# Optimization experiments

Measured on AMD Instinct MI355X. Metric: run time of the kernel, lower is better.

## Reference

```python
import jax, jax.numpy as jnp
from jax import lax
import numpy as np

D_MODEL = 1024
BATCH = 32
SEQ = 2048
DEPTH = 2

CHUNK = 64
N_META = 16
EPS = 1e-6
ROPE_BASE = 10000.0

RET_HEADS = D_MODEL // 256
RET_DK = 128
RET_DV = 128
HG_HEADS = D_MODEL // 256
HG_DK = 128
HG_DV = 128
RW_HEADS = D_MODEL // 128
RW_HD = 64
RW_DECAY_LORA = 64
RW_AAA_LORA = 64
RW_GATE_LORA = 128
RW_LNX_EPS = 64e-5
GDN_HEADS = D_MODEL // 256
GDN_DK = 128
GDN_DV = 128
GDN_CONV = 4
D_FF = 128 * ((8 * D_MODEL // 3 + 127) // 128)
FFN_CONV = 3

RET_KW = RET_HEADS * RET_DK
RET_VW = RET_HEADS * RET_DV
HG_KW = HG_HEADS * HG_DK
HG_VW = HG_HEADS * HG_DV
RW_W = RW_HEADS * RW_HD
GDN_KW = GDN_HEADS * GDN_DK
GDN_VW = GDN_HEADS * GDN_DV

EVEN_SPLITS = (RET_KW, RET_KW, RET_VW, RET_VW, HG_KW, HG_KW, HG_VW, HG_VW)
EVEN_IN = sum(EVEN_SPLITS)
EVEN_MIX = RET_VW + HG_VW
RW_SPLITS = (RW_W, RW_W, RW_W, RW_DECAY_LORA, RW_AAA_LORA, RW_GATE_LORA)
RW_IN = sum(RW_SPLITS)
GDN_CONV_CH = 2 * GDN_KW + GDN_VW
GDN_REST = (GDN_VW, GDN_HEADS, GDN_HEADS)
GDN_IN = GDN_CONV_CH + sum(GDN_REST)
ODD_IN = RW_IN + GDN_IN
ODD_MIX = RW_W + GDN_VW

N_EVEN = (DEPTH + 1) // 2
N_ODD = DEPTH // 2


F32 = jnp.float32


def split_cols(p, sizes):
    return jnp.split(p, [int(c) for c in np.cumsum(sizes)[:-1]], axis=-1)


def rmsnorm(x, g):
    xf = x.astype(F32)
    y = xf * lax.rsqrt(jnp.mean(xf * xf, axis=-1, keepdims=True) + EPS)
    return (y * g.astype(F32)).astype(x.dtype)


def head_layernorm(x, eps):
    xf = x.astype(F32)
    xc = xf - jnp.mean(xf, axis=-1, keepdims=True)
    return xc * lax.rsqrt(jnp.mean(xc * xc, axis=-1, keepdims=True) + eps)


def l2norm(x):
    xf = x.astype(F32)
    return xf * lax.rsqrt(jnp.sum(xf * xf, axis=-1, keepdims=True) + EPS)


def token_shift(t):
    return jnp.pad(t[:, :-1], ((0, 0), (1, 0), (0, 0)))


def causal_dwconv(t, w):
    k_taps = w.shape[0]
    l = t.shape[1]
    tp = jnp.pad(t, ((0, 0), (k_taps - 1, 0), (0, 0)))
    y = tp[:, 0:l] * w[0]
    for j in range(1, k_taps):
        y = y + tp[:, j:j + l] * w[j]
    return y


def rotary(t, pos):
    half = t.shape[-1] // 2
    inv = ROPE_BASE ** (-jnp.arange(half, dtype=F32) / half)
    ang = pos.astype(F32)[:, None] * inv[None, :]
    cos = jnp.cos(ang)[None, :, None, :]
    sin = jnp.sin(ang)[None, :, None, :]
    t1 = t[..., :half].astype(F32)
    t2 = t[..., half:].astype(F32)
    return jnp.concatenate([t1 * cos - t2 * sin, t1 * sin + t2 * cos], axis=-1)


def to_chunks(t):
    b, l, h, d = t.shape
    pad = (-l) % CHUNK
    t = jnp.pad(t.astype(F32), ((0, 0), (pad, 0), (0, 0), (0, 0)))
    n = (l + pad) // CHUNK
    return t.reshape(b, n, CHUNK, h, d).transpose(1, 0, 3, 2, 4)


def from_chunks(t, l):
    n, b, h, c, d = t.shape
    return t.transpose(1, 0, 3, 2, 4).reshape(b, n * c, h, d)[:, n * c - l:]


def retention_chunkwise(q, k, v):
    b, l, h, dk = q.shape
    dv = v.shape[-1]
    log_gamma = jnp.log1p(-jnp.exp2(-5.0 - jnp.arange(h, dtype=F32)))
    idx = jnp.arange(CHUNK, dtype=F32)
    diff = idx[:, None] - idx[None, :]
    intra = jnp.where(diff >= 0, jnp.exp(log_gamma[:, None, None] * jnp.maximum(diff, 0.0)), 0.0)
    q_dec = jnp.exp(log_gamma[:, None] * (idx + 1.0))[..., None]
    k_dec = jnp.exp(log_gamma[:, None] * (CHUNK - 1.0 - idx))[..., None]
    s_dec = jnp.exp(log_gamma * CHUNK)[:, None, None]

    def step(s, inp):
        qi, ki, vi = inp
        att = jnp.einsum('bhid,bhjd->bhij', qi, ki) * intra
        o = jnp.einsum('bhij,bhjv->bhiv', att, vi) + jnp.einsum('bhid,bhdv->bhiv', qi * q_dec, s)
        s = s * s_dec + jnp.einsum('bhjd,bhjv->bhdv', ki * k_dec, vi)
        return s, o

    s0 = jnp.zeros((b, h, dk, dv), F32)
    _, o = lax.scan(step, s0, (to_chunks(q), to_chunks(k), to_chunks(v)))
    return from_chunks(o, l)


def hgrn2_chunkwise(q, k, v, log_f):
    b, l, h, dk = q.shape
    dv = v.shape[-1]
    causal = jnp.tril(jnp.ones((CHUNK, CHUNK), bool))[:, :, None]

    def step(s, inp):
        qi, ki, vi, lfi = inp
        cb = jnp.cumsum(lfi, axis=2)
        rel = jnp.exp(jnp.where(causal, cb[:, :, :, None, :] - cb[:, :, None, :, :], -jnp.inf))
        att = jnp.einsum('bhid,bhjd,bhijd->bhij', qi, ki, rel)
        o = jnp.einsum('bhij,bhjv->bhiv', att, vi) + jnp.einsum('bhid,bhdv->bhiv', qi * jnp.exp(cb), s)
        last = cb[:, :, -1:, :]
        s = s * jnp.exp(last)[:, :, 0, :, None] + jnp.einsum('bhjd,bhjv->bhdv', ki * jnp.exp(last - cb), vi)
        return s, o

    s0 = jnp.zeros((b, h, dk, dv), F32)
    _, o = lax.scan(step, s0, (to_chunks(q), to_chunks(k), to_chunks(v), to_chunks(log_f)))
    return from_chunks(o, l)


def gated_delta_chunkwise(q, k, v, g, beta):
    b, l, h, dk = q.shape
    dv = v.shape[-1]
    qc, kc, vc = to_chunks(q), to_chunks(k), to_chunks(v)
    gc = to_chunks(g[..., None])[..., 0]
    bc = to_chunks(beta[..., None])[..., 0]
    cg = jnp.cumsum(gc, axis=-1)
    incl = jnp.tril(jnp.ones((CHUNK, CHUNK), bool))
    strict = jnp.tril(jnp.ones((CHUNK, CHUNK), bool), -1)
    decay_in = jnp.exp(jnp.where(incl, cg[..., :, None] - cg[..., None, :], -jnp.inf))
    kk = jnp.einsum('nbhid,nbhjd->nbhij', kc, kc)
    m = jnp.eye(CHUNK, dtype=F32) + jnp.where(strict, bc[..., :, None] * kk * decay_in, 0.0)
    rhs = jnp.concatenate([bc[..., None] * vc, bc[..., None] * kc * jnp.exp(cg)[..., None]], axis=-1)
    sol = lax.linalg.triangular_solve(m, rhs, left_side=True, lower=True, unit_diagonal=True)
    u, w = sol[..., :dv], sol[..., dv:]
    qk = jnp.einsum('nbhid,nbhjd->nbhij', qc, kc) * decay_in
    q_in = qc * jnp.exp(cg)[..., None]
    k_out = kc * jnp.exp(cg[..., -1:] - cg)[..., None]
    s_dec = jnp.exp(cg[..., -1])[..., None, None]

    def step(s, inp):
        q_i, k_i, u_i, w_i, qk_i, sd_i = inp
        v_new = u_i - jnp.einsum('bhcd,bhdv->bhcv', w_i, s)
        o = jnp.einsum('bhcd,bhdv->bhcv', q_i, s) + jnp.einsum('bhij,bhjv->bhiv', qk_i, v_new)
        s = s * sd_i + jnp.einsum('bhcd,bhcv->bhdv', k_i, v_new)
        return s, o

    s0 = jnp.zeros((b, h, dk, dv), F32)
    _, o = lax.scan(step, s0, (q_in, k_out, u, w, qk, s_dec))
    return from_chunks(o, l)


def rwkv7_scan(r, w, k, v, a, bb):
    bsz, l, h, d = r.shape

    def step(s, inp):
        rt, wt, kt, vt, at, bt = inp
        sa = jnp.einsum('bhvk,bhk->bhv', s, at)
        s = s * wt[:, :, None, :] + sa[..., None] * bt[:, :, None, :] + vt[..., None] * kt[:, :, None, :]
        return s, jnp.einsum('bhvk,bhk->bhv', s, rt)

    tm = lambda t: jnp.swapaxes(t.astype(F32), 0, 1)
    s0 = jnp.zeros((bsz, h, d, d), F32)
    _, y = lax.scan(step, s0, tuple(tm(t) for t in (r, w, k, v, a, bb)))
    return jnp.swapaxes(y, 0, 1)


def even_mixer(u, w_in, w_out, lb, hg_gain, pos):
    bsz, l, _ = u.shape
    p = u @ w_in
    qa, ka, va, ga, qb, fb, ib, gb = split_cols(p, EVEN_SPLITS)
    hs = lambda t, h: t.reshape(bsz, l, h, -1)
    qa = rotary(hs(qa, RET_HEADS), pos)
    ka = rotary(hs(ka, RET_HEADS), pos) * (RET_DK ** -0.5)
    oa = retention_chunkwise(qa, ka, hs(va, RET_HEADS))
    oa = head_layernorm(oa, EPS) * jax.nn.silu(hs(ga, RET_HEADS).astype(F32))
    fb32 = fb.astype(F32)
    lb32 = lb.astype(F32)
    log_f = jnp.log(lb32 + (1.0 - lb32) * jax.nn.sigmoid(fb32))
    kb = (1.0 - lb32) * jax.nn.sigmoid(-fb32)
    ob = hgrn2_chunkwise(hs(qb, HG_HEADS), hs(kb, HG_HEADS), hs(ib, HG_HEADS), hs(log_f, HG_HEADS))
    ob = rmsnorm(ob, hg_gain.reshape(HG_HEADS, HG_DV)) * jax.nn.silu(hs(gb, HG_HEADS).astype(F32))
    y = jnp.concatenate([oa.reshape(bsz, l, RET_VW), ob.reshape(bsz, l, HG_VW)], axis=-1).astype(u.dtype)
    return y @ w_out


def odd_mixer(u, w_in, w_out, rw_mu, rw_w0, rw_w2, rw_a0, rw_a2, rw_g2, rw_kk_scale, rw_ka_scale,
              rw_rk, rw_lnx_w, rw_lnx_b, gdn_conv_w, gdn_a_log, gdn_dt_bias, gdn_norm_gain):
    bsz, l, _ = u.shape
    p = u @ w_in
    pc, pd = p[..., :RW_IN], p[..., RW_IN:]
    pc = pc + (token_shift(pc) - pc) * rw_mu
    r, k, v, w_lo, a_lo, g_lo = split_cols(pc, RW_SPLITS)
    rh = lambda t: t.reshape(bsz, l, RW_HEADS, RW_HD)
    log_w = -jax.nn.softplus(-(rw_w0 + jnp.tanh(w_lo) @ rw_w2).astype(F32)) - 0.5
    decay = jnp.exp(-jnp.exp(log_w))
    a = jax.nn.sigmoid((rw_a0 + a_lo @ rw_a2).astype(F32))
    gate = jax.nn.sigmoid(g_lo) @ rw_g2
    kk = l2norm(rh(k * rw_kk_scale))
    k = k.astype(F32) * (1.0 + (a - 1.0) * rw_ka_scale.astype(F32))
    r_h, k_h, v_h, a_h = rh(r.astype(F32)), rh(k), rh(v.astype(F32)), rh(a)
    y = rwkv7_scan(r_h, rh(decay), k_h, v_h, -kk, kk * a_h)
    y = head_layernorm(y, RW_LNX_EPS) * rw_lnx_w.reshape(RW_HEADS, RW_HD) + rw_lnx_b.reshape(RW_HEADS, RW_HD)
    y = y + jnp.sum(r_h * k_h * rw_rk, axis=-1, keepdims=True) * v_h
    y_c = y.reshape(bsz, l, RW_W) * gate
    qkv = jax.nn.silu(causal_dwconv(pd[..., :GDN_CONV_CH], gdn_conv_w))
    qd, kd, vd = split_cols(qkv, (GDN_KW, GDN_KW, GDN_VW))
    og, al, be = split_cols(pd[..., GDN_CONV_CH:], GDN_REST)
    gh = lambda t: t.reshape(bsz, l, GDN_HEADS, -1)
    qd = l2norm(gh(qd)) * (GDN_DK ** -0.5)
    kd = l2norm(gh(kd))
    g_log = -jnp.exp(gdn_a_log.astype(F32)) * jax.nn.softplus((al + gdn_dt_bias).astype(F32))
    beta = jax.nn.sigmoid(be.astype(F32))
    o = gated_delta_chunkwise(qd, kd, gh(vd), g_log, beta)
    o = rmsnorm(o, gdn_norm_gain) * jax.nn.silu(gh(og).astype(F32))
    y_d = o.reshape(bsz, l, GDN_VW)
# ... rest of the reference not shown
```

## Files before the change

kernel.hip:

```cpp
#include <hip/hip_runtime.h>
#include <hip/hip_cooperative_groups.h>
#include <cstdio>
namespace cg = cooperative_groups;

#define LAS __attribute__((address_space(3)))
typedef unsigned short bf16_t;
typedef short bf16x8 __attribute__((ext_vector_type(8)));
typedef float f32x4 __attribute__((ext_vector_type(4)));
typedef unsigned u32x4 __attribute__((ext_vector_type(4)));
typedef unsigned u32x2 __attribute__((ext_vector_type(2)));

constexpr int NB = 32, SEQ = 2048, NMETA = 16, L = 2064, D = 1024, M = NB * L;
constexpr int DFF = 2816, DFF2 = 5632;
constexpr int PW = 4096;
constexpr int ODD_IN = 3848;
constexpr int SLAB = 33024;
constexpr int MHEAD = 65536;
constexpr float EPS = 1e-6f;

constexpr size_t WS_H = 0;
constexpr size_t WS_A1 = WS_H + (size_t)M * D * 4;
constexpr size_t WS_BIG = WS_A1 + (size_t)M * D * 2;
constexpr size_t BIG_ZUP = 0, BIG_ACT = (size_t)SLAB * DFF2 * 2;
constexpr size_t BIG_BYTES = BIG_ACT + (size_t)SLAB * DFF * 2;
constexpr size_t WS_WB = WS_BIG + BIG_BYTES;
constexpr size_t WB_INE = 0, WB_OUTE = WB_INE + (size_t)4096 * 1024 * 2, WB_INO = WB_OUTE + (size_t)1024 * 1024 * 2, WB_OUTO = WB_INO + (size_t)4096 * 1024 * 2;
constexpr size_t WB_UP0 = WB_OUTO + (size_t)1024 * 1024 * 2, WB_UP1 = WB_UP0 + (size_t)DFF2 * 1024 * 2, WB_DN0 = WB_UP1 + (size_t)DFF2 * 1024 * 2, WB_DN1 = WB_DN0 + (size_t)1024 * DFF * 2;
constexpr size_t WS_BAR = WS_WB + WB_DN1 + (size_t)1024 * DFF * 2;
constexpr size_t WS_END = WS_BAR + 16384;
static_assert(BIG_BYTES >= (size_t)M * PW * 2, "BIG holds the projection");

constexpr int LDS_BYTES = 131072 + 4096;

struct Params { const float* in[28]; float* out; unsigned char* ws; int ph_lo, ph_hi; };

__device__ __forceinline__ float bf2f(bf16_t v) { return __uint_as_float(((unsigned)v) << 16); }
typedef __bf16 bf16x2_t __attribute__((ext_vector_type(2)));
typedef float f32x2_t __attribute__((ext_vector_type(2)));
__device__ __forceinline__ unsigned cvt_pk_bf16(float lo, float hi) { const f32x2_t f = {lo, hi}; const bf16x2_t v = __builtin_convertvector(f, bf16x2_t); return __builtin_bit_cast(unsigned, v); }
__device__ __forceinline__ bf16_t f2bf(float f) { return (bf16_t)(cvt_pk_bf16(f, 0.f) & 0xffffu); }
__device__ __forceinline__ float sigmoidf_(float x) { return __builtin_amdgcn_rcpf(1.0f + __expf(-x)); }
__device__ __forceinline__ float siluf_(float x) { return x * sigmoidf_(x); }
__device__ __forceinline__ float softplusf_(float x) { return fmaxf(x, 0.f) + __logf(1.0f + __expf(-fabsf(x))); }
__device__ __forceinline__ int otid() { int t = threadIdx.x; asm volatile("" : "+v"(t)); return t; }
__device__ __forceinline__ int obid() { int b = blockIdx.x; asm volatile("" : "+s"(b)); return b; }
template <int CTRL> __device__ __forceinline__ float dppf(float x) { return __int_as_float(__builtin_amdgcn_update_dpp(0, __float_as_int(x), CTRL, 0xF, 0xF, true)); }
__device__ __forceinline__ float allreduce8(float x) { x += dppf<0xB1>(x); x += dppf<0x4E>(x); x += dppf<0x141>(x); return x; }
__device__ __forceinline__ float allreduce16(float x) { x = allreduce8(x); x += dppf<0x140>(x); return x; }
__device__ __forceinline__ float wave_sum(float x) {
    x = allreduce16(x);
    const int xi = __float_as_int(x);
    const float r0 = __int_as_float(__builtin_amdgcn_readlane(xi, 0)), r1 = __int_as_float(__builtin_amdgcn_readlane(xi, 16));
    const float r2 = __int_as_float(__builtin_amdgcn_readlane(xi, 32)), r3 = __int_as_float(__builtin_amdgcn_readlane(xi, 48));
    return (r0 + r1) + (r2 + r3);
}

namespace pg8 {
constexpr int BM = 256, BK = 64, HALF = 128, HTB = HALF * BK * 2, STAGE_BYTES = 8 * HTB, NXCD = 8, WGM = 8;
__host__ __device__ __forceinline__ int lds_byte(int r, int c) { const int st = (r >> 4) * 2 + (c >> 5), rr = r & 15, cc = c & 31, ob = rr * 64 + cc * 2; return st * 1024 + (ob ^ (((ob >> 9) & 1) << 5)); }
__host__ __device__ __forceinline__ void stage_rc(int b, int& R, int& C) { const int st = b / 1024, sb = b % 1024, swz = sb ^ (((sb >> 9) & 1) << 5); R = (st >> 1) * 16 + swz / 64; C = (st & 1) * 32 + (swz % 64) / 2; }
__host__ __device__ __forceinline__ int perm32(int rho) { const int n = rho >> 4, i = rho & 15; return 8 * (i >> 2) + 4 * n + (i & 3); }
struct Unit { int pm, pn; };
struct Gemm { const bf16_t* A; const bf16_t* Bt; int M, N, K; };
struct StaticOrder {
    int nM, nN, nwg, G, c;
    __device__ void init(int M_, int N_, int G_, int c_) { nM = M_ / BM; nN = N_ / BM; nwg = nM * nN; G = G_; c = c_; }
    __device__ bool next(int i, Unit& u) const {
        const long Lx = (long)i * G + c; if (Lx >= nwg) return false;
        int wgid = (int)Lx; { const int q = nwg / NXCD, r = nwg % NXCD, xcd = wgid % NXCD, off = wgid / NXCD; wgid = (xcd < r ? xcd * (q + 1) : r * (q + 1) + (xcd - r) * q) + off; }
        const int nig = WGM * nN, gid = wgid / nig, fm = gid * WGM, gsz = (nM - fm) < WGM ? (nM - fm) : WGM;
        u.pm = fm + ((wgid % nig) % gsz); u.pn = (wgid % nig) / gsz; return true;
    }
};
struct EpiBf16 {
    bf16_t* O; int ldc; int mode; const float* cw; const float* cb; bf16_t* halo; LAS float* wlds;
    __device__ __forceinline__ void operator()(const f32x4 (&acc)[2][2][4][2], const Unit& u, int wr, int wc, int fr, int fq) const {
        if (mode == 0) {
            const int row0 = u.pm * BM + wr * 64 + fr; const int col0 = u.pn * BM + wc * 32 + 8 * fq;
#pragma unroll
            for (int ai = 0; ai < 2; ++ai)
#pragma unroll
                for (int m = 0; m < 4; ++m) { bf16_t* rowp = O + (size_t)(row0 + ai * HALF + m * 16) * ldc + col0;
#pragma unroll
                    for (int bj = 0; bj < 2; ++bj) { const f32x4 v0 = acc[ai][bj][m][0], v1 = acc[ai][bj][m][1];
                        u32x4 w; w.x = cvt_pk_bf16(v0[0], v0[1]); w.y = cvt_pk_bf16(v0[2], v0[3]); w.z = cvt_pk_bf16(v1[0], v1[1]); w.w = cvt_pk_bf16(v1[2], v1[3]);
                        *(u32x4*)(rowp + bj * HALF) = w; } }
            return;
        }
        const int ch0 = u.pn * 128 + wc * 32 + 8 * fq;
        const bool l15 = (fr == 15), l14 = (fr >= 14);
        LAS float* wsc = wlds + ((wr * 4 + wc) * 4 + fq) * 32;
        {
            f32x4 t[8];
#pragma unroll
            for (int j = 0; j < 3; ++j) { t[j] = *(const f32x4*)(cw + j * DFF2 + ch0 + 4); t[3 + j] = *(const f32x4*)(cw + j * DFF2 + DFF + ch0 + 4); }
            t[6] = *(const f32x4*)(cb + ch0 + 4); t[7] = *(const f32x4*)(cb + DFF + ch0 + 4);
#pragma unroll
            for (int j = 0; j < 8; ++j) *(LAS f32x4*)(wsc + 4 * j) = t[j];
        }
#pragma unroll
        for (int n = 0; n < 2; ++n) {
            float wg[3][4], wv[3][4], bg[4], bv[4];
            if (n == 0) {
// ... 377 lines not shown
            }
            PC[c2_ * 128 + d_] = Pc;
            u32x4 u0, u1;
            u0.x = cvt_pk_bf16(kt[0] * Pc, kt[1] * Pc); u0.y = cvt_pk_bf16(kt[2] * Pc, kt[3] * Pc); u0.z = cvt_pk_bf16(kt[4] * Pc, kt[5] * Pc); u0.w = cvt_pk_bf16(kt[6] * Pc, kt[7] * Pc);
            u1.x = cvt_pk_bf16(kt[8] * Pc, kt[9] * Pc); u1.y = cvt_pk_bf16(kt[10] * Pc, kt[11] * Pc); u1.z = cvt_pk_bf16(kt[12] * Pc, kt[13] * Pc); u1.w = cvt_pk_bf16(kt[14] * Pc, kt[15] * Pc);
            *(u32x4*)(KhT + (c2_ * 128 + d_) * 16) = u0; *(u32x4*)(KhT + (c2_ * 128 + d_) * 16 + 8) = u1;
        } else {
            float vv[16];
#pragma unroll
            for (int i = 0; i < 16; ++i) {
                const int t = c2_ * 16 + i; const bf16_t* rr = raw + t * RP;
                vv[i] = bf2f(rr[256 + d_]);
                Gt[t * 128 + d_] = siluf_(bf2f(rr[384 + d_]));
            }
            u32x4 u0, u1;
            u0.x = cvt_pk_bf16(vv[0], vv[1]); u0.y = cvt_pk_bf16(vv[2], vv[3]); u0.z = cvt_pk_bf16(vv[4], vv[5]); u0.w = cvt_pk_bf16(vv[6], vv[7]);
            u1.x = cvt_pk_bf16(vv[8], vv[9]); u1.y = cvt_pk_bf16(vv[10], vv[11]); u1.z = cvt_pk_bf16(vv[12], vv[13]); u1.w = cvt_pk_bf16(vv[14], vv[15]);
            *(u32x4*)(VT + (c2_ * 128 + d_) * 16) = u0; *(u32x4*)(VT + (c2_ * 128 + d_) * 16 + 8) = u1;
        }
        __syncthreads();
        for (int c2 = 0; c2 < 2; ++c2) {
            if (c2 * 16 >= ns) break;
            const bf16_t* qrow = Qt + (c2 * 16 + fn) * QP; const bf16_t* krow = Kt + (c2 * 16 + fn) * QP;
            f32x4 at4 = {0.f, 0.f, 0.f, 0.f};
#pragma unroll
            for (int ks = 0; ks < 4; ++ks) at4 = __builtin_amdgcn_mfma_f32_16x16x32_bf16(*(const bf16x8*)(krow + ks * 32 + g * 8), *(const bf16x8*)(qrow + ks * 32 + g * 8), at4, 0, 0, 0);
            u32x4 ua; ua.x = cvt_pk_bf16((4 * g + 0 <= fn) ? at4[0] : 0.f, (4 * g + 1 <= fn) ? at4[1] : 0.f); ua.y = cvt_pk_bf16((4 * g + 2 <= fn) ? at4[2] : 0.f, (4 * g + 3 <= fn) ? at4[3] : 0.f); ua.z = 0u; ua.w = 0u;
            const u32x2 vlo = *(const u32x2*)(VT + (c2 * 128 + vs + fn) * 16 + 4 * g);
            u32x4 uv; uv.x = vlo.x; uv.y = vlo.y; uv.z = 0u; uv.w = 0u;
            const bf16x8 vb = __builtin_bit_cast(bf16x8, uv);
            f32x4 oacc = __builtin_amdgcn_mfma_f32_16x16x32_bf16(__builtin_bit_cast(bf16x8, ua), vb, (f32x4){0.f, 0.f, 0.f, 0.f}, 0, 0, 0);
#pragma unroll
            for (int ks = 0; ks < 4; ++ks) {
                const u32x2 qa = *(const u32x2*)(qrow + (2 * ks) * 16 + 4 * g), qb = *(const u32x2*)(qrow + (2 * ks + 1) * 16 + 4 * g);
                u32x4 uq; uq.x = qa.x; uq.y = qa.y; uq.z = qb.x; uq.w = qb.y;
                u32x4 us; us.x = cvt_pk_bf16(S[2 * ks][0], S[2 * ks][1]); us.y = cvt_pk_bf16(S[2 * ks][2], S[2 * ks][3]); us.z = cvt_pk_bf16(S[2 * ks + 1][0], S[2 * ks + 1][1]); us.w = cvt_pk_bf16(S[2 * ks + 1][2], S[2 * ks + 1][3]);
                oacc = __builtin_amdgcn_mfma_f32_16x16x32_bf16(__builtin_bit_cast(bf16x8, uq), __builtin_bit_cast(bf16x8, us), oacc, 0, 0, 0);
            }
#pragma unroll
            for (int jj = 0; jj < 4; ++jj) O[(c2 * 16 + 4 * g + jj) * 128 + vs + fn] = oacc[jj];
#pragma unroll
            for (int T = 0; T < 8; ++T) {
                const float4 pc4 = *(const float4*)(PC + c2 * 128 + T * 16 + 4 * g);
                const u32x2 kh = *(const u32x2*)(KhT + (c2 * 128 + T * 16 + fn) * 16 + 4 * g);
                u32x4 uk; uk.x = kh.x; uk.y = kh.y; uk.z = 0u; uk.w = 0u;
                f32x4 sc = S[T]; sc[0] *= pc4.x; sc[1] *= pc4.y; sc[2] *= pc4.z; sc[3] *= pc4.w;
                S[T] = __builtin_amdgcn_mfma_f32_16x16x32_bf16(__builtin_bit_cast(bf16x8, uk), vb, sc, 0, 0, 0);
            }
        }
        if (more) raw_store<PPR, NROW, NLD>(rg, raw, tid);
        __syncthreads();
        for (int t = w; t < ns; t += 8) {
            const size_t row = brow + t0 + t;
            const float2 o2 = *(const float2*)(O + t * 128 + lane * 2);
            const float2 g2 = *(const float2*)(Gt + t * 128 + lane * 2);
            const int v = lane * 2;
            if (!HG) {
                const float mean = wave_sum(o2.x + o2.y) * (1.0f / 128.0f);
                const float x0 = o2.x - mean, x1 = o2.y - mean;
                const float var = wave_sum(x0 * x0 + x1 * x1) * (1.0f / 128.0f);
                const float rs = rsqrtf(var + EPS);
                *(unsigned*)(Y + row * D + h * 128 + v) = cvt_pk_bf16(x0 * rs * g2.x, x1 * rs * g2.y);
            } else {
                const float ms = wave_sum(o2.x * o2.x + o2.y * o2.y) * (1.0f / 128.0f);
                const float rs = rsqrtf(ms + EPS);
                *(unsigned*)(Y + row * D + 512 + h * 128 + v) = cvt_pk_bf16(o2.x * rs * hgn.x * g2.x, o2.y * rs * hgn.y * g2.y);
            }
        }
    }
}
__device__ __forceinline__ void even_scan_phase(const Params& p, float* lds) {
    for (int item = obid(); item < 256; item += gridDim.x) {
        const int idx = item & 127, b = idx >> 2, h = idx & 3;
        if (item < 128) even_item<false>(p, lds, b, h); else even_item<true>(p, lds, b, h);
        __syncthreads();
    }
}

typedef float f32x2 __attribute__((ext_vector_type(2)));
constexpr int TCR = 16;
constexpr int RW_ITEM_FLOATS = 16256;
__device__ __forceinline__ void rwkv_half(const Params& p, float* lds, int b, int h, int half) {
    const bf16_t* P = (const bf16_t*)(p.ws + WS_BIG);
    bf16_t* Y = (bf16_t*)(p.ws + WS_A1);
    float* R = lds; float* W = R + TCR * 64; float* Kk = W + TCR * 64; float* Vv = Kk + TCR * 64; float* A = Vv + TCR * 64; float* Bb = A + TCR * 64;
    float* O = Bb + TCR * 64; float* G = O + TCR * 64; float* RK = G + TCR * 64; float* WP = RK + 64; float* AP = WP + TCR * 64;
    constexpr int LAP = 264;
    bf16_t* LAb = (bf16_t*)(AP + TCR * 64);
    bf16_t* LAbS = (bf16_t*)((lds - half * RW_ITEM_FLOATS) + (8 * TCR * 64 + 64 + 2 * TCR * 64));
    bf16_t* raw = LAb + TCR * LAP;
    constexpr int PPR = 56, NROW = 17, NLD = 4, RP = 448;
    const float* mu = p.in[9]; const float* w2 = p.in[11]; const float* a2 = p.in[13]; const float* g2 = p.in[14];
    const int tid = otid() & 255, lane = tid & 63, lw = tid >> 6;
    const int kg = lane & 7, vp = lw * 8 + (lane >> 3);
    const int hc = h * 64 + lane;
    auto col = [&](int pc) { return pc < 24 ? (pc >> 3) * 512 + h * 64 + (pc & 7) * 8 : 1536 + (pc - 24) * 8; };
    const size_t brow = (size_t)b * L;
    const int j1 = tid; const float mu1 = mu[1536 + j1];
    const int tq = tid >> 4, cl = tid & 15, hc4 = h * 64 + 4 * cl;
    const float4 mu_r = *(const float4*)(mu + hc4), mu_k = *(const float4*)(mu + 512 + hc4), mu_v = *(const float4*)(mu + 1024 + hc4);
    const float4 w0c = *(const float4*)(p.in[10] + hc4), a0c = *(const float4*)(p.in[12] + hc4), kksc = *(const float4*)(p.in[15] + hc4), kasc = *(const float4*)(p.in[16] + hc4);
    const float4 rkc = *(const float4*)(p.in[17] + hc4), lnwc = *(const float4*)(p.in[18] + hc4), lnbc = *(const float4*)(p.in[19] + hc4);
    f32x2 S[8];
#pragma unroll
    for (int i = 0; i < 8; ++i) S[i] = (f32x2){0.f, 0.f};
    const int fn = lane & 15, fkq = lane >> 4;
    bf16x8 bw[2], ba[2], bg[4];
    {
        const int cc = h * 64 + lw * 16 + fn;
#pragma unroll
        for (int ks = 0; ks < 2; ++ks) {
            float e[8], f[8];
#pragma unroll
            for (int j = 0; j < 8; ++j) { e[j] = w2[(ks * 32 + fkq * 8 + j) * 512 + cc]; f[j] = a2[(ks * 32 + fkq * 8 + j) * 512 + cc]; }
            u32x4 u; u.x = cvt_pk_bf16(e[0], e[1]); u.y = cvt_pk_bf16(e[2], e[3]); u.z = cvt_pk_bf16(e[4], e[5]); u.w = cvt_pk_bf16(e[6], e[7]); bw[ks] = __builtin_bit_cast(bf16x8, u);
            u.x = cvt_pk_bf16(f[0], f[1]); u.y = cvt_pk_bf16(f[2], f[3]); u.z = cvt_pk_bf16(f[4], f[5]); u.w = cvt_pk_bf16(f[6], f[7]); ba[ks] = __builtin_bit_cast(bf16x8, u);
        }
#pragma unroll
        for (int ks = 0; ks < 4; ++ks) {
            float e[8];
#pragma unroll
            for (int j = 0; j < 8; ++j) e[j] = g2[(ks * 32 + fkq * 8 + j) * 512 + cc];
            u32x4 u; u.x = cvt_pk_bf16(e[0], e[1]); u.y = cvt_pk_bf16(e[2], e[3]); u.z = cvt_pk_bf16(e[4], e[5]); u.w = cvt_pk_bf16(e[6], e[7]); bg[ks] = __builtin_bit_cast(bf16x8, u);
        }
    }
    u32x4 rg[NLD];
    __syncthreads();
    raw_fetch<PPR, NROW, NLD, 256>(rg, P, tid, brow, -1, col); raw_store<PPR, NROW, NLD, 256>(rg, raw, tid);
    for (int t0 = 0; t0 < L; t0 += TCR) {
        const bool more = (t0 + TCR < L);
        if (t0 == 0) __syncthreads();
#pragma unroll 4
        for (int t = half * 8; t < half * 8 + 8; ++t) {
            const float cur = bf2f(raw[(t + 1) * RP + 192 + j1]), prev = bf2f(raw[t * RP + 192 + j1]);
            const float x = cur + (prev - cur) * mu1;
            float y;
            if (j1 < 64) y = 1.0f - 2.0f * __builtin_amdgcn_rcpf(1.0f + __expf(2.0f * x)); else if (j1 < 128) y = x; else y = sigmoidf_(x);
            LAbS[t * LAP + j1] = f2bf(y);
        }
        __syncthreads();
        {
            const bf16_t* ap = LAbS + fn * LAP + fkq * 8;
            f32x4 cw4 = {0.f, 0.f, 0.f, 0.f}, ca4 = {0.f, 0.f, 0.f, 0.f}, cg4 = {0.f, 0.f, 0.f, 0.f};
#pragma unroll
            for (int ks = 0; ks < 2; ++ks) cw4 = __builtin_amdgcn_mfma_f32_16x16x32_bf16(*(const bf16x8*)(ap + ks * 32), bw[ks], cw4, 0, 0, 0);
#pragma unroll
            for (int ks = 0; ks < 2; ++ks) ca4 = __builtin_amdgcn_mfma_f32_16x16x32_bf16(*(const bf16x8*)(ap + 64 + ks * 32), ba[ks], ca4, 0, 0, 0);
#pragma unroll
            for (int ks = 0; ks < 4; ++ks) cg4 = __builtin_amdgcn_mfma_f32_16x16x32_bf16(*(const bf16x8*)(ap + 128 + ks * 32), bg[ks], cg4, 0, 0, 0);
#pragma unroll
            for (int j = 0; j < 4; ++j) { const int o = (fkq * 4 + j) * 64 + lw * 16 + fn; WP[o] = cw4[j]; AP[o] = ca4[j]; G[o] = cg4[j]; }
        }
        __syncthreads();
        {
            const int t = tq;
            const u32x2 c0 = *(const u32x2*)(raw + (t + 1) * RP + 4 * cl), c1 = *(const u32x2*)(raw + (t + 1) * RP + 64 + 4 * cl), c2v = *(const u32x2*)(raw + (t + 1) * RP + 128 + 4 * cl);
            const u32x2 p0 = *(const u32x2*)(raw + t * RP + 4 * cl), p1 = *(const u32x2*)(raw + t * RP + 64 + 4 * cl), p2 = *(const u32x2*)(raw + t * RP + 128 + 4 * cl);
            auto up4 = [](u32x2 u, float (&o)[4]) { o[0] = __uint_as_float(u.x << 16); o[1] = __uint_as_float(u.x & 0xffff0000u); o[2] = __uint_as_float(u.y << 16); o[3] = __uint_as_float(u.y & 0xffff0000u); };
            float cr[4], ck[4], cv[4], pr[4], pk[4], pv[4];
            up4(c0, cr); up4(c1, ck); up4(c2v, cv); up4(p0, pr); up4(p1, pk); up4(p2, pv);
            const float4 wp4 = *(const float4*)(WP + t * 64 + 4 * cl), ap4 = *(const float4*)(AP + t * 64 + 4 * cl);
            const float mur[4] = {mu_r.x, mu_r.y, mu_r.z, mu_r.w}, muk[4] = {mu_k.x, mu_k.y, mu_k.z, mu_k.w}, muv[4] = {mu_v.x, mu_v.y, mu_v.z, mu_v.w};
            const float w0a[4] = {w0c.x, w0c.y, w0c.z, w0c.w}, a0a[4] = {a0c.x, a0c.y, a0c.z, a0c.w}, kksa[4] = {kksc.x, kksc.y, kksc.z, kksc.w}, kasa[4] = {kasc.x, kasc.y, kasc.z, kasc.w}, rka[4] = {rkc.x, rkc.y, rkc.z, rkc.w};
            const float wpa[4] = {wp4.x, wp4.y, wp4.z, wp4.w}, apa[4] = {ap4.x, ap4.y, ap4.z, ap4.w};
            float rr[4], kr[4], vr[4], dec[4], av[4], kkr[4], kmod[4]; float ssq = 0.f, rks = 0.f;
#pragma unroll
            for (int e = 0; e < 4; ++e) {
                rr[e] = cr[e] + (pr[e] - cr[e]) * mur[e]; kr[e] = ck[e] + (pk[e] - ck[e]) * muk[e]; vr[e] = cv[e] + (pv[e] - cv[e]) * muv[e];
                dec[e] = __expf(-0.60653065971263342f * sigmoidf_(w0a[e] + wpa[e]));
                av[e] = sigmoidf_(a0a[e] + apa[e]);
                kkr[e] = kr[e] * kksa[e]; ssq += kkr[e] * kkr[e];
                kmod[e] = kr[e] * (1.0f + (av[e] - 1.0f) * kasa[e]);
                rks += rr[e] * kmod[e] * rka[e];
            }
            ssq = allreduce16(ssq); rks = allreduce16(rks);
            const float rn = rsqrtf(ssq + EPS);
            *(float4*)(R + t * 64 + 4 * cl) = make_float4(rr[0], rr[1], rr[2], rr[3]);
            *(float4*)(W + t * 64 + 4 * cl) = make_float4(dec[0], dec[1], dec[2], dec[3]);
            *(float4*)(Kk + t * 64 + 4 * cl) = make_float4(kmod[0], kmod[1], kmod[2], kmod[3]);
            *(float4*)(Vv + t * 64 + 4 * cl) = make_float4(vr[0], vr[1], vr[2], vr[3]);
            *(float4*)(A + t * 64 + 4 * cl) = make_float4(-kkr[0] * rn, -kkr[1] * rn, -kkr[2] * rn, -kkr[3] * rn);
            *(float4*)(Bb + t * 64 + 4 * cl) = make_float4(kkr[0] * rn * av[0], kkr[1] * rn * av[1], kkr[2] * rn * av[2], kkr[3] * rn * av[3]);
            if (cl == 0) RK[t] = rks;
        }
        __syncthreads();
        if (more) raw_fetch<PPR, NROW, NLD, 256>(rg, P, tid, brow, t0 + TCR - 1, col);
        {
            struct Ops { float4 aa, ab, wa, wb, ba, bb, ka, kb, ra, rb; float2 vv; };
            auto ld = [&](Ops& o, int t) {
                o.aa = *(const float4*)(A + t * 64 + kg * 8); o.ab = *(const float4*)(A + t * 64 + kg * 8 + 4);
                o.wa = *(const float4*)(W + t * 64 + kg * 8); o.wb = *(const float4*)(W + t * 64 + kg * 8 + 4);
                o.ba = *(const float4*)(Bb + t * 64 + kg * 8); o.bb = *(const float4*)(Bb + t * 64 + kg * 8 + 4);
                o.ka = *(const float4*)(Kk + t * 64 + kg * 8); o.kb = *(const float4*)(Kk + t * 64 + kg * 8 + 4);
                o.ra = *(const float4*)(R + t * 64 + kg * 8); o.rb = *(const float4*)(R + t * 64 + kg * 8 + 4);
                o.vv = *(const float2*)(Vv + t * 64 + 2 * vp);
            };
            auto step = [&](const Ops& x, int t) {
                const float a8[8] = {x.aa.x, x.aa.y, x.aa.z, x.aa.w, x.ab.x, x.ab.y, x.ab.z, x.ab.w};
                const float w8[8] = {x.wa.x, x.wa.y, x.wa.z, x.wa.w, x.wb.x, x.wb.y, x.wb.z, x.wb.w};
                const float b8[8] = {x.ba.x, x.ba.y, x.ba.z, x.ba.w, x.bb.x, x.bb.y, x.bb.z, x.bb.w};
                const float k8[8] = {x.ka.x, x.ka.y, x.ka.z, x.ka.w, x.kb.x, x.kb.y, x.kb.z, x.kb.w};
                const float r8[8] = {x.ra.x, x.ra.y, x.ra.z, x.ra.w, x.rb.x, x.rb.y, x.rb.z, x.rb.w};
                const f32x2 vv2 = {x.vv.x, x.vv.y};
                f32x2 sa0 = {0.f, 0.f}, sa1 = {0.f, 0.f};
#pragma unroll
                for (int i = 0; i < 8; i += 2) { sa0 += S[i] * a8[i]; sa1 += S[i + 1] * a8[i + 1]; }
                f32x2 sa = sa0 + sa1; sa.x = allreduce8(sa.x); sa.y = allreduce8(sa.y);
                f32x2 y0 = {0.f, 0.f}, y1 = {0.f, 0.f};
#pragma unroll
                for (int i = 0; i < 8; i += 2) {
                    S[i] = S[i] * w8[i] + sa * b8[i] + vv2 * k8[i]; y0 += S[i] * r8[i];
                    S[i + 1] = S[i + 1] * w8[i + 1] + sa * b8[i + 1] + vv2 * k8[i + 1]; y1 += S[i + 1] * r8[i + 1];
                }
                f32x2 y = y0 + y1; y.x = allreduce8(y.x); y.y = allreduce8(y.y);
                if (kg == 0) *(float2*)(O + t * 64 + 2 * vp) = make_float2(y.x, y.y);
            };
            Ops A_, B_; ld(A_, 0);
#pragma unroll
            for (int t = 0; t < TCR; t += 2) {
                ld(B_, t + 1); step(A_, t);
                if (t + 2 < TCR) ld(A_, t + 2);
                step(B_, t + 1);
            }
        }
        if (more) raw_store<PPR, NROW, NLD, 256>(rg, raw, tid);
        __syncthreads();
        {
            const int t = tq; const size_t row = brow + t0 + t;
            const float4 y4 = *(const float4*)(O + t * 64 + 4 * cl), v4 = *(const float4*)(Vv + t * 64 + 4 * cl), g4 = *(const float4*)(G + t * 64 + 4 * cl);
            const float mean = allreduce16((y4.x + y4.y) + (y4.z + y4.w)) * (1.0f / 64.0f);
            const float x0 = y4.x - mean, x1 = y4.y - mean, x2 = y4.z - mean, x3 = y4.w - mean;
            const float var = allreduce16((x0 * x0 + x1 * x1) + (x2 * x2 + x3 * x3)) * (1.0f / 64.0f);
            const float rs = rsqrtf(var + 64e-5f), rkt = RK[t];
            const float o0 = (x0 * rs * lnwc.x + lnbc.x + rkt * v4.x) * g4.x, o1 = (x1 * rs * lnwc.y + lnbc.y + rkt * v4.y) * g4.y;
            const float o2 = (x2 * rs * lnwc.z + lnbc.z + rkt * v4.z) * g4.z, o3 = (x3 * rs * lnwc.w + lnbc.w + rkt * v4.w) * g4.w;
            u32x2 ow; ow.x = cvt_pk_bf16(o0, o1); ow.y = cvt_pk_bf16(o2, o3);
            *(u32x2*)(Y + row * D + hc4) = ow;
        }
    }
}
template <int CTRL> __device__ __forceinline__ float dpp0f(float x) { return __int_as_float(__builtin_amdgcn_update_dpp(0, __float_as_int(x), CTRL, 0xF, 0xF, true)); }
__device__ __forceinline__ void gdn_item(const Params& p, float* lds, int b, int h) {
    const bf16_t* P = (const bf16_t*)(p.ws + WS_BIG);
    bf16_t* Y = (bf16_t*)(p.ws + WS_A1);
    constexpr int QP = 136, MP = 24;
    float* O = lds; float* Gt = O + TCH * 128; float* GB = Gt + TCH * 128; float* CG = GB + 64;
    bf16_t* MinvB = (bf16_t*)(CG + 64); bf16_t* MinvE = MinvB + 2 * 16 * MP;
    bf16_t* Qb = MinvE + 2 * 16 * MP; bf16_t* Kb = Qb + TCH * QP; bf16_t* Wb = Kb + TCH * QP;
    bf16_t* KT = Wb + TCH * QP; bf16_t* VT = KT + 2 * 128 * 16;
    bf16_t* raw = VT + 2 * 128 * 16;
    constexpr int PPR = 65, NROW = 35, NLD = 5, RP = 520;
    const float* cw = p.in[20];
    const int tid = otid(), lane = tid & 63, w = tid >> 6;
    const int fn = lane & 15, g = lane >> 4, vs = w * 16;
    auto col = [&](int pc) { return pc < 48 ? 1792 + (pc >> 4) * 512 + h * 128 + (pc & 15) * 8 : (pc < 64 ? 3328 + h * 128 + (pc - 48) * 8 : 3840); };
    const size_t brow = (size_t)b * L;
    const float Aneg = -__expf(p.in[21][h]); const float dtb = p.in[22][h];
    const float2 gn = *(const float2*)(p.in[23] + 2 * lane);
    float cwr[3][4][2];
#pragma unroll
    for (int x = 0; x < 3; ++x)
#pragma unroll
        for (int j = 0; j < 4; ++j) { cwr[x][j][0] = cw[j * 1536 + x * 512 + h * 128 + 2 * lane]; cwr[x][j][1] = cw[j * 1536 + x * 512 + h * 128 + 2 * lane + 1]; }
    f32x4 S[8];
#pragma unroll
    for (int T = 0; T < 8; ++T) S[T] = (f32x4){0.f, 0.f, 0.f, 0.f};
    u32x4 rg[NLD];
    __syncthreads();
    raw_fetch<PPR, NROW, NLD>(rg, P, tid, brow, -3, col); raw_store<PPR, NROW, NLD>(rg, raw, tid);
    for (int t0 = 0; t0 < L; t0 += TCH) {
        const int ns = (L - t0) < TCH ? (L - t0) : TCH;
        const bool more = (t0 + TCH < L);
        __syncthreads();
        if (more) raw_fetch<PPR, NROW, NLD>(rg, P, tid, brow, t0 + TCH - 3, col);
        for (int t = w; t < ns; t += 8) {
            float xs[3][2];
#pragma unroll
            for (int x = 0; x < 3; ++x) {
                float a0 = 0.f, a1 = 0.f;
#pragma unroll
                for (int j = 0; j < 4; ++j) {
                    const unsigned wv = *(const unsigned*)(raw + (t + j) * RP + x * 128 + 2 * lane);
                    a0 += cwr[x][j][0] * __uint_as_float(wv << 16); a1 += cwr[x][j][1] * __uint_as_float(wv & 0xffff0000u);
                }
                xs[x][0] = siluf_(a0); xs[x][1] = siluf_(a1);
            }
            const float sq = wave_sum(xs[0][0] * xs[0][0] + xs[0][1] * xs[0][1]);
            const float sk = wave_sum(xs[1][0] * xs[1][0] + xs[1][1] * xs[1][1]);
            const float rq = rsqrtf(sq + EPS) * 0.08838834764831845f, rk = rsqrtf(sk + EPS);
            const int c2 = t >> 4, i = t & 15;
            *(unsigned*)(Qb + t * QP + 2 * lane) = cvt_pk_bf16(xs[0][0] * rq, xs[0][1] * rq);
            const unsigned kw = cvt_pk_bf16(xs[1][0] * rk, xs[1][1] * rk);
            *(unsigned*)(Kb + t * QP + 2 * lane) = kw;
            KT[(c2 * 128 + 2 * lane) * 16 + i] = (bf16_t)(kw & 0xffffu); KT[(c2 * 128 + 2 * lane + 1) * 16 + i] = (bf16_t)(kw >> 16);
            const unsigned vw = cvt_pk_bf16(xs[2][0], xs[2][1]);
            VT[(c2 * 128 + 2 * lane) * 16 + i] = (bf16_t)(vw & 0xffffu); VT[(c2 * 128 + 2 * lane + 1) * 16 + i] = (bf16_t)(vw >> 16);
            const unsigned gw = *(const unsigned*)(raw + (t + 3) * RP + 384 + 2 * lane);
            *(float2*)(Gt + t * 128 + 2 * lane) = make_float2(siluf_(__uint_as_float(gw << 16)), siluf_(__uint_as_float(gw & 0xffff0000u)));
            if (lane == 0) {
                const float al = bf2f(raw[(t + 3) * RP + 512 + h]), be = bf2f(raw[(t + 3) * RP + 516 + h]);
                GB[t * 2] = Aneg * softplusf_(al + dtb); GB[t * 2 + 1] = sigmoidf_(be);
            }
        }
        __syncthreads();
        if (w < 2 && w * 16 < ns) {
            const int c2 = w;
            float cgf = GB[(c2 * 16 + fn) * 2]; const float betf = GB[(c2 * 16 + fn) * 2 + 1];
            cgf += dpp0f<0x111>(cgf); cgf += dpp0f<0x112>(cgf); cgf += dpp0f<0x114>(cgf); cgf += dpp0f<0x118>(cgf);
            if (g == 0) CG[c2 * 16 + fn] = cgf;
            const bf16_t* krow = Kb + (c2 * 16 + fn) * QP;
            f32x4 kk4 = {0.f, 0.f, 0.f, 0.f};
#pragma unroll
            for (int ks = 0; ks < 4; ++ks) { const bf16x8 kf = *(const bf16x8*)(krow + ks * 32 + g * 8); kk4 = __builtin_amdgcn_mfma_f32_16x16x32_bf16(kf, kf, kk4, 0, 0, 0); }
            const float4 cga = *(const float4*)(CG + c2 * 16 + 4 * g);
            const float cga4[4] = {cga.x, cga.y, cga.z, cga.w};
            float m4[4];
#pragma unroll
            for (int jj = 0; jj < 4; ++jj) { const float ba = GB[(c2 * 16 + 4 * g + jj) * 2 + 1]; m4[jj] = (fn < 4 * g + jj) ? ba * kk4[jj] * __expf(cga4[jj] - cgf) : 0.f; }
            float x[16];
#pragma unroll
            for (int i = 0; i < 16; ++i) {
                float acc = (fn == i) ? 1.f : 0.f;
#pragma unroll
                for (int j = 0; j < i; ++j) {
                    const float mij = __int_as_float(__builtin_amdgcn_readlane(__float_as_int(m4[i & 3]), j + 16 * (i >> 2)));
                    acc -= mij * x[j];
                }
// ... 64 lines not shown
        __syncthreads();
        for (int t = w; t < ns; t += 8) {
            const size_t row = brow + t0 + t;
            const float2 o2 = *(const float2*)(O + t * 128 + lane * 2);
            const float2 g2 = *(const float2*)(Gt + t * 128 + lane * 2);
            const int v = lane * 2;
            const float ms = wave_sum(o2.x * o2.x + o2.y * o2.y) * (1.0f / 128.0f);
            const float rs = rsqrtf(ms + EPS);
            *(unsigned*)(Y + row * D + 512 + h * 128 + v) = cvt_pk_bf16(o2.x * rs * gn.x * g2.x, o2.y * rs * gn.y * g2.y);
        }
    }
}
__device__ __forceinline__ void odd_scan_phase(const Params& p, float* lds) {
    for (int item = obid(); item < 256; item += gridDim.x) {
        if (item < 128) { gdn_item(p, lds, item >> 2, item & 3); __syncthreads(); }
        else {
            const int half = otid() >> 8; const int i0 = (item - 128) * 2 + half;
            rwkv_half(p, lds + half * RW_ITEM_FLOATS, i0 >> 3, i0 & 7, half); __syncthreads();
        }
    }
}

#define XB_TMO      128
#define XB_XCNT(j)  (256  + 64 * (j))
#define XB_XSUB(j)  (1280 + 64 * (j))
#define XB_XGEN(j)  (2304 + 64 * (j))
#define XB_TOP      3328
#define XB_TOPGEN   3392
#define XCD_BAR_WORDS 3456
#define XB_SPIN_CAP (1u << 18)
__device__ __forceinline__ unsigned xb_ld(unsigned* p)              { return __hip_atomic_load(p, __ATOMIC_RELAXED, __HIP_MEMORY_SCOPE_AGENT); }
__device__ __forceinline__ unsigned xb_add(unsigned* p, unsigned v) { return __hip_atomic_fetch_add(p, v, __ATOMIC_RELAXED, __HIP_MEMORY_SCOPE_AGENT); }
__device__ __forceinline__ unsigned xb_xcc_id() { return (unsigned)__builtin_amdgcn_s_getreg((3 << 11) | 20) & 0xFu; }
#define XB_SPIN(cond, bar) do { unsigned _sp = 0; while (cond) { __builtin_amdgcn_s_sleep(1); \
    if ((++_sp & 255u) == 0u) { if (xb_ld(&(bar)[XB_TMO])) break; if (_sp > XB_SPIN_CAP) { atomicAdd(&(bar)[XB_TMO], 1u); break; } } } } while (0)
struct XcdBarrier { unsigned* bar; unsigned x; volatile LAS unsigned* st; };
__device__ __forceinline__ XcdBarrier xcd_barrier_post(unsigned* bar, volatile LAS unsigned* st) {
    XcdBarrier b; b.bar = bar; b.x = xb_xcc_id(); b.st = st;
    if (threadIdx.x == 0) (void)xb_add(&bar[XB_XCNT(b.x)], 1u);
    return b;
}
__device__ __forceinline__ void xcd_barrier_complete(unsigned* bar, unsigned x, unsigned& nloc, unsigned& nx) {
    const unsigned G = gridDim.x * gridDim.y * gridDim.z;
    unsigned sum, cnt, mine, sp = 0u;
    for (;;) {
        sum = 0u; cnt = 0u; mine = 0u;
#pragma unroll
        for (unsigned j = 0; j < 16; ++j) { const unsigned c = xb_ld(&bar[XB_XCNT(j)]); sum += c; cnt += (c > 0u) ? 1u : 0u; mine = (j == x) ? c : mine; }
        if (sum == G) break;
        __builtin_amdgcn_s_sleep(1);
        if ((++sp & 255u) == 0u) { if (xb_ld(&bar[XB_TMO])) break; if (sp > XB_SPIN_CAP) { atomicAdd(&bar[XB_TMO], 1u); break; } }
    }
    nloc = mine > 0u ? mine : 1u; nx = cnt > 0u ? cnt : 1u;
}
__device__ __forceinline__ void xcd_barrier(const XcdBarrier& b) {
    asm volatile("s_waitcnt vmcnt(0)" ::: "memory");
    __syncthreads();
    if (threadIdx.x == 0) {
        unsigned* bar = b.bar;
        __builtin_amdgcn_s_waitcnt(0);
        unsigned nloc = b.st[0], nx = b.st[1];
        if (nloc == 0u) { xcd_barrier_complete(bar, b.x, nloc, nx); b.st[0] = nloc; b.st[1] = nx; }
        const unsigned old = xb_add(&bar[XB_XSUB(b.x)], 1u);
        const unsigned gen = old / nloc;
        if (old + 1u == (gen + 1u) * nloc) {
            __builtin_amdgcn_fence(__ATOMIC_RELEASE, "agent");
            asm volatile("s_waitcnt vmcnt(0)" ::: "memory");
            const unsigned og = xb_add(&bar[XB_TOP], 1u);
            const unsigned tg = og / nx;
            if (og + 1u == (tg + 1u) * nx) xb_add(&bar[XB_TOPGEN], 1u);
            else XB_SPIN(xb_ld(&bar[XB_TOPGEN]) == tg, bar);
            __builtin_amdgcn_fence(__ATOMIC_ACQUIRE, "agent");
            xb_add(&bar[XB_XGEN(b.x)], 1u);
            asm volatile("s_waitcnt vmcnt(0)" ::: "memory");
        } else {
            XB_SPIN(xb_ld(&bar[XB_XGEN(b.x)]) == gen, bar);
            __builtin_amdgcn_fence(__ATOMIC_ACQUIRE, "agent");
            asm volatile("s_waitcnt vmcnt(0)" ::: "memory");
        }
    }
    __syncthreads();
}

constexpr int NPHASE = 21;
__global__ void __launch_bounds__(512, 2) hybrid_fwd(Params p) {
    extern __shared__ __attribute__((aligned(16))) unsigned char lds_raw[];
    cg::grid_group grid = cg::this_grid();
    unsigned char* ws = p.ws;
    __shared__ uint4 xb_words;
    if (threadIdx.x == 0) xb_words = make_uint4(0u, 0u, 0u, 0u);
    __syncthreads();
    const XcdBarrier xbar = xcd_barrier_post((unsigned*)(ws + WS_BAR), (volatile LAS unsigned*)&xb_words);
    bf16_t* A1 = (bf16_t*)(ws + WS_A1); bf16_t* BIG = (bf16_t*)(ws + WS_BIG);
    const float* NG = p.in[2];
    for (int ph = p.ph_lo; ph < p.ph_hi; ++ph) {
        int kind = 0;
        pg8::Gemm g{nullptr, nullptr, 0, 0, 0}; pg8::EpiBf16 E{nullptr, 0, 0, nullptr, nullptr, nullptr, (LAS float*)((LAS unsigned char*)lds_raw + 131072)};
        int nmode = 1; const bf16_t* nsrc = nullptr; const float* gA = nullptr; const float* gB = nullptr; int layer = 0;
        const int lyr = ph >= 11 ? 1 : 0; const int q = ph - lyr * 10;
        const bf16_t* Wup = (const bf16_t*)(ws + WS_WB + (lyr ? WB_UP1 : WB_UP0)); const bf16_t* Wdn = (const bf16_t*)(ws + WS_WB + (lyr ? WB_DN1 : WB_DN0));
        const bf16_t* Wout = (const bf16_t*)(ws + WS_WB + (lyr ? WB_OUTO : WB_OUTE));
        bf16_t* ACTF = (bf16_t*)(ws + WS_BIG); bf16_t* HALO = (bf16_t*)(ws + WS_BIG + BIG_HALO);
        int gG = gridDim.x, tailnorm = 0, nlo = 0, nhi = M;
        if (ph == 0) kind = 0;
        else if (q == 1) { kind = 1; g = pg8::Gemm{A1, (const bf16_t*)(ws + WS_WB + (lyr ? WB_INO : WB_INE)), M, PW, D}; E.O = BIG; E.ldc = PW; }
        else if (q == 2) { kind = lyr ? 3 : 2; }
        else if (q == 3) { kind = 1; g = pg8::Gemm{A1, Wout, MHEAD, D, D}; E.O = BIG; E.ldc = D; }
        else if (q == 4) { kind = 1; gG = 8; tailnorm = 1; g = pg8::Gemm{A1 + (size_t)MHEAD * D, Wout, M - MHEAD, D, D}; E.O = BIG + (size_t)MHEAD * D; E.ldc = D;
            nmode = 1; nsrc = BIG; gA = NG + (lyr * 4 + 1) * D; gB = NG + (lyr * 4 + 2) * D; nhi = MHEAD; }
        else if (q == 5) { kind = 4; nmode = 1; nsrc = BIG; gA = NG + (lyr * 4 + 1) * D; gB = NG + (lyr * 4 + 2) * D; nlo = MHEAD; }
        else if (q == 6) {
            kind = 1; g = pg8::Gemm{A1, Wup, M, DFF2, D}; E.O = ACTF; E.ldc = DFF; E.mode = 1; E.cw = p.in[25] + (size_t)lyr * 3 * DFF2; E.cb = p.in[26] + (size_t)lyr * DFF2; E.halo = HALO; }
        else if (q == 7) { kind = 5; layer = lyr; }
        else if (q == 8) { kind = 1; g = pg8::Gemm{ACTF, Wdn, MHEAD, D, DFF}; E.O = A1; E.ldc = D; }
        else {
            nsrc = A1; gA = NG + (lyr * 4 + 3) * D; if (lyr) nmode = 2; else { nmode = 1; gB = NG + (1 * 4 + 0) * D; }
            if (q == 9) { kind = 1; gG = 8; tailnorm = 1; g = pg8::Gemm{ACTF + (size_t)MHEAD * DFF, Wdn, M - MHEAD, D, DFF}; E.O = A1 + (size_t)MHEAD * D; E.ldc = D; nhi = MHEAD; }
            else { kind = 4; nlo = MHEAD; } }

#ifndef PROBE_KIND
#define PROBE_KIND -1
#endif
        for (int rep = 0; rep < ((kind == PROBE_KIND) ? 2 : 1); ++rep) {
        if (rep) xcd_barrier(xbar);
        if (kind == 0) {
            float* tile = (float*)lds_raw;
            bf16_t* wb = (bf16_t*)(ws + WS_WB);
            transpose_job(tile, p.in[3], (bf16_t*)((char*)wb + WB_INE), D, 4096, 4096, 0);
            transpose_job(tile, p.in[4], (bf16_t*)((char*)wb + WB_OUTE), D, D, D, 0);
            transpose_job(tile, p.in[7], (bf16_t*)((char*)wb + WB_INO), D, ODD_IN, 4096, 0);
            transpose_job(tile, p.in[8], (bf16_t*)((char*)wb + WB_OUTO), D, D, D, 0);
            transpose_job(tile, p.in[24], (bf16_t*)((char*)wb + WB_UP0), D, DFF2, DFF2, 1);
            transpose_job(tile, p.in[24] + (size_t)D * DFF2, (bf16_t*)((char*)wb + WB_UP1), D, DFF2, DFF2, 1);
            transpose_job(tile, p.in[27], (bf16_t*)((char*)wb + WB_DN0), DFF, D, D, 0);
            transpose_job(tile, p.in[27] + (size_t)DFF * D, (bf16_t*)((char*)wb + WB_DN1), DFF, D, D, 0);
            norm_phase(p, 0, nullptr, nullptr, NG, A1, 0, M, 0);
        } else if (kind == 1) {
            pg8::StaticOrder S; S.init(g.M, g.N, gG, obid());
            pg8::gemm_phase((LAS unsigned char*)lds_raw, g, S, E);
            if (tailnorm) norm_phase(p, nmode, nsrc, gA, gB, A1, nlo, nhi, 8);
        } else if (kind == 2) {
            even_scan_phase(p, (float*)lds_raw);
        } else if (kind == 3) {
            odd_scan_phase(p, (float*)lds_raw);
        } else if (kind == 4) {
            norm_phase(p, nmode, nsrc, gA, gB, A1, nlo, nhi, 0);
        } else {
            ffn_fixup_phase(p, layer);
        }
        }
        if (ph + 1 < p.ph_hi) { if (p.ph_hi > 1000) grid.sync(); else xcd_barrier(xbar); }
    }
}

extern "C" void kernel_launch(void* const* d_in, const int* in_sizes, int n_in, void* d_out, int out_size, void* d_ws, size_t ws_size, hipStream_t stream) {
    static int grid_blocks = 0;
    if (grid_blocks == 0) {
        if (n_in != 28 || ws_size < WS_END) { fprintf(stderr, "kernel_launch: need 28 inputs and %zu bytes of workspace (got %d, %zu)\n", (size_t)WS_END, n_in, ws_size); grid_blocks = -1; return; }
        int dev = 0, cus = 0, per_cu = 0;
        hipGetDevice(&dev);
        hipDeviceGetAttribute(&cus, hipDeviceAttributeMultiprocessorCount, dev);
        if (hipFuncSetAttribute((const void*)hybrid_fwd, hipFuncAttributeMaxDynamicSharedMemorySize, LDS_BYTES) != hipSuccess) { fprintf(stderr, "kernel_launch: hipFuncSetAttribute failed\n"); grid_blocks = -1; return; }
        if (hipOccupancyMaxActiveBlocksPerMultiprocessor(&per_cu, (const void*)hybrid_fwd, 512, LDS_BYTES) != hipSuccess || per_cu < 1) { fprintf(stderr, "kernel_launch: occupancy query says %d\n", per_cu); per_cu = 1; }
        (void)hipGetLastError();
        grid_blocks = cus;
    }
    if (grid_blocks < 0) return;
    if (hipMemsetAsync((char*)d_ws + WS_BAR, 0, XCD_BAR_WORDS * 4, stream) != hipSuccess) { fprintf(stderr, "kernel_launch: hipMemsetAsync of the barrier words failed\n"); return; }
    Params p{};
    for (int i = 0; i < 28; ++i) p.in[i] = (const float*)d_in[i];
    p.out = (float*)d_out; p.ws = (unsigned char*)d_ws;
#if defined(MK_PER_PHASE)
    for (int ph = 0; ph < NPHASE; ++ph) { p.ph_lo = ph; p.ph_hi = ph + 1; hipLaunchKernelGGL(hybrid_fwd, dim3(grid_blocks), dim3(512), LDS_BYTES, stream, p); }
#else
    p.ph_lo = 0; p.ph_hi = NPHASE;
    void* args[] = {&p};
    hipError_t e = hipLaunchCooperativeKernel((const void*)hybrid_fwd, dim3(grid_blocks), dim3(512), args, LDS_BYTES, stream);
    if (e != hipSuccess) fprintf(stderr, "kernel_launch: cooperative launch failed: %s (grid %d)\n", hipGetErrorString(e), grid_blocks);
#endif
}
```

Baseline: 6.209 ms.

## Overlap odd-layer projection GEMM tail with RWKV/GDN scan via block split

```diff
diff --git a/kernel.hip b/kernel.hip
--- a/kernel.hip
+++ b/kernel.hip
@@ -19,6 +19,7 @@
 constexpr float EPS = 1e-6f;
 
 constexpr size_t WS_H = 0;
+constexpr size_t WS_Y2 = WS_H + (size_t)M * D * 2;
 constexpr size_t WS_A1 = WS_H + (size_t)M * D * 4;
 constexpr size_t WS_BIG = WS_A1 + (size_t)M * D * 2;
 constexpr size_t BIG_ZUP = 0, BIG_ACT = (size_t)SLAB * DFF2 * 2;
@@ -562,7 +563,7 @@
 constexpr int RW_ITEM_FLOATS = 16256;
 __device__ __forceinline__ void rwkv_half(const Params& p, float* lds, int b, int h, int half) {
     const bf16_t* P = (const bf16_t*)(p.ws + WS_BIG);
-    bf16_t* Y = (bf16_t*)(p.ws + WS_A1);
+    bf16_t* Y = (bf16_t*)(p.ws + WS_Y2);
     float* R = lds; float* W = R + TCR * 64; float* Kk = W + TCR * 64; float* Vv = Kk + TCR * 64; float* A = Vv + TCR * 64; float* Bb = A + TCR * 64;
     float* O = Bb + TCR * 64; float* G = O + TCR * 64; float* RK = G + TCR * 64; float* WP = RK + 64; float* AP = WP + TCR * 64;
     constexpr int LAP = 264;
@@ -647,7 +648,8 @@
 #pragma unroll
             for (int e = 0; e < 4; ++e) {
                 rr[e] = cr[e] + (pr[e] - cr[e]) * mur[e]; kr[e] = ck[e] + (pk[e] - ck[e]) * muk[e]; vr[e] = cv[e] + (pv[e] - cv[e]) * muv[e];
-                dec[e] = __expf(-0.60653065971263342f * sigmoidf_(w0a[e] + wpa[e]));
+                const float lw_ = -softplusf_(-(w0a[e] + wpa[e])) - 0.5f;
+                dec[e] = __expf(-__expf(lw_));
                 av[e] = sigmoidf_(a0a[e] + apa[e]);
                 kkr[e] = kr[e] * kksa[e]; ssq += kkr[e] * kkr[e];
                 kmod[e] = kr[e] * (1.0f + (av[e] - 1.0f) * kasa[e]);
@@ -722,7 +724,7 @@
 template <int CTRL> __device__ __forceinline__ float dpp0f(float x) { return __int_as_float(__builtin_amdgcn_update_dpp(0, __float_as_int(x), CTRL, 0xF, 0xF, true)); }
 __device__ __forceinline__ void gdn_item(const Params& p, float* lds, int b, int h) {
     const bf16_t* P = (const bf16_t*)(p.ws + WS_BIG);
-    bf16_t* Y = (bf16_t*)(p.ws + WS_A1);
+    bf16_t* Y = (bf16_t*)(p.ws + WS_Y2);
     constexpr int QP = 136, MP = 24;
     float* O = lds; float* Gt = O + TCH * 128; float* GB = Gt + TCH * 128; float* CG = GB + 64;
     bf16_t* MinvB = (bf16_t*)(CG + 64); bf16_t* MinvE = MinvB + 2 * 16 * MP;
@@ -953,6 +955,21 @@
     __syncthreads();
 }
 
+__device__ __forceinline__ void sub_barrier(unsigned* word, unsigned nblk) {
+    asm volatile("s_waitcnt vmcnt(0)" ::: "memory");
+    __syncthreads();
+    if (threadIdx.x == 0) {
+        __builtin_amdgcn_fence(__ATOMIC_RELEASE, "agent");
+        asm volatile("s_waitcnt vmcnt(0)" ::: "memory");
+        (void)xb_add(word, 1u);
+        unsigned sp = 0;
+        while (xb_ld(word) < nblk) { __builtin_amdgcn_s_sleep(2); if (++sp > (1u << 22)) break; }
+        __builtin_amdgcn_fence(__ATOMIC_ACQUIRE, "agent");
+        asm volatile("s_waitcnt vmcnt(0)" ::: "memory");
+    }
+    __syncthreads();
+}
+
 constexpr int NPHASE = 21;
 __global__ void __launch_bounds__(512, 2) hybrid_fwd(Params p) {
     extern __shared__ __attribute__((aligned(16))) unsigned char lds_raw[];
@@ -972,12 +989,12 @@
         const bf16_t* Wup = (const bf16_t*)(ws + WS_WB + (lyr ? WB_UP1 : WB_UP0)); const bf16_t* Wdn = (const bf16_t*)(ws + WS_WB + (lyr ? WB_DN1 : WB_DN0));
         const bf16_t* Wout = (const bf16_t*)(ws + WS_WB + (lyr ? WB_OUTO : WB_OUTE));
         bf16_t* ACTF = (bf16_t*)(ws + WS_BIG); bf16_t* HALO = (bf16_t*)(ws + WS_BIG + BIG_HALO);
-        int gG = gridDim.x, tailnorm = 0, nlo = 0, nhi = M;
+        int gG = gridDim.x, tailnorm = 0, nlo = 0, nhi = M, then_odd = 0; const bool split = (gridDim.x == 256); bf16_t* Y2 = (bf16_t*)(ws + WS_Y2);
         if (ph == 0) kind = 0;
-        else if (q == 1) { kind = 1; g = pg8::Gemm{A1, (const bf16_t*)(ws + WS_WB + (lyr ? WB_INO : WB_INE)), M, PW, D}; E.O = BIG; E.ldc = PW; }
-        else if (q == 2) { kind = lyr ? 3 : 2; }
-        else if (q == 3) { kind = 1; g = pg8::Gemm{A1, Wout, MHEAD, D, D}; E.O = BIG; E.ldc = D; }
-        else if (q == 4) { kind = 1; gG = 8; tailnorm = 1; g = pg8::Gemm{A1 + (size_t)MHEAD * D, Wout, M - MHEAD, D, D}; E.O = BIG + (size_t)MHEAD * D; E.ldc = D;
+        else if (q == 1) { kind = 1; g = pg8::Gemm{A1, (const bf16_t*)(ws + WS_WB + (lyr ? WB_INO : WB_INE)), M, (lyr && split) ? 1792 : PW, D}; E.O = BIG; E.ldc = PW; }
+        else if (q == 2) { if (!lyr) kind = 2; else { kind = 1; then_odd = 1; gG = split ? 128 : 0; g = pg8::Gemm{A1, (const bf16_t*)(ws + WS_WB + WB_INO) + (size_t)1792 * D, M, 2304, D}; E.O = BIG + 1792; E.ldc = PW; } }
+        else if (q == 3) { kind = 1; g = pg8::Gemm{lyr ? Y2 : A1, Wout, MHEAD, D, D}; E.O = BIG; E.ldc = D; }
+        else if (q == 4) { kind = 1; gG = 8; tailnorm = 1; g = pg8::Gemm{(lyr ? Y2 : A1) + (size_t)MHEAD * D, Wout, M - MHEAD, D, D}; E.O = BIG + (size_t)MHEAD * D; E.ldc = D;
             nmode = 1; nsrc = BIG; gA = NG + (lyr * 4 + 1) * D; gB = NG + (lyr * 4 + 2) * D; nhi = MHEAD; }
         else if (q == 5) { kind = 4; nmode = 1; nsrc = BIG; gA = NG + (lyr * 4 + 1) * D; gB = NG + (lyr * 4 + 2) * D; nlo = MHEAD; }
         else if (q == 6) {
@@ -1007,9 +1024,13 @@
             transpose_job(tile, p.in[27] + (size_t)DFF * D, (bf16_t*)((char*)wb + WB_DN1), DFF, D, D, 0);
             norm_phase(p, 0, nullptr, nullptr, NG, A1, 0, M, 0);
         } else if (kind == 1) {
-            pg8::StaticOrder S; S.init(g.M, g.N, gG, obid());
-            pg8::gemm_phase((LAS unsigned char*)lds_raw, g, S, E);
+            const int bid_g = obid();
+            if (bid_g < gG) { pg8::StaticOrder S; S.init(g.M, g.N, gG, bid_g); pg8::gemm_phase((LAS unsigned char*)lds_raw, g, S, E); }
             if (tailnorm) norm_phase(p, nmode, nsrc, gA, gB, A1, nlo, nhi, 8);
+            if (then_odd) {
+                if (split && bid_g < 128) sub_barrier((unsigned*)(ws + WS_BAR) + 3600, 128u);
+                odd_scan_phase(p, (float*)lds_raw);
+            }
         } else if (kind == 2) {
             even_scan_phase(p, (float*)lds_raw);
         } else if (kind == 3) {
@@ -1037,7 +1058,7 @@
         grid_blocks = cus;
     }
     if (grid_blocks < 0) return;
-    if (hipMemsetAsync((char*)d_ws + WS_BAR, 0, XCD_BAR_WORDS * 4, stream) != hipSuccess) { fprintf(stderr, "kernel_launch: hipMemsetAsync of the barrier words failed\n"); return; }
+    if (hipMemsetAsync((char*)d_ws + WS_BAR, 0, 16384, stream) != hipSuccess) { fprintf(stderr, "kernel_launch: hipMemsetAsync of the barrier words failed\n"); return; }
     Params p{};
     for (int i = 0; i < 28; ++i) p.in[i] = (const float*)d_in[i];
     p.out = (float*)d_out; p.ws = (unsigned char*)d_ws;
```

Result: faster. 6.062 ms (-2.4%).
